# Performance work log

Measured on AMD Instinct MI355X. Metric: run time of the kernel, lower is better.

The kernel has to match this reference:

```python
import math
import jax
import jax.numpy as jnp
from jax import lax

D_MODEL = 1024
BATCH = 1
SEQ = 16384
DEPTH = 2

GRID_W = 64
CTX_LEN = 256
N_EVEN = (DEPTH + 1) // 2
N_ODD = DEPTH // 2
D_S5 = D_MODEL // 2
S5_GROUP = 16
S5_GROUPS = D_S5 // S5_GROUP
S5_STATE = 64
DT_MIN = 0.001
DT_MAX = 0.1
D_POOL = D_MODEL - D_S5
POOL_WINDOWS = (2, 4, 8, 16)
POOL_GROUP = D_POOL // len(POOL_WINDOWS)
HEAD_DIM = 64
N_HEADS = D_MODEL // HEAD_DIM
N_KV_HEADS = N_HEADS // 4
KV_GROUP = N_HEADS // N_KV_HEADS
D_ATTN = N_HEADS * HEAD_DIM
D_KV = N_KV_HEADS * HEAD_DIM
ROPE_AXIS_DIM = HEAD_DIM // 2
ROPE_THETA = 10000.0
Q_BLOCK = 128
D_FF = 4 * D_MODEL
N_MOD = 6
EPS = 1e-6


F32 = jnp.float32


def rmsnorm(x, g):
    xf = x.astype(F32)
    y = xf * lax.rsqrt(jnp.mean(jnp.square(xf), axis=-1, keepdims=True) + EPS) * g.astype(F32)
    return y.astype(x.dtype)


def modulate(h, shift, scale):
    return h * (1.0 + scale) + shift


def sq_relu_mlp(h, w1, w2):
    return jnp.square(jax.nn.relu(h @ w1)) @ w2


def axial_rope_tables(row_ids, col_ids):
    inv_freq = ROPE_THETA ** (-jnp.arange(0, ROPE_AXIS_DIM, 2, dtype=F32) / ROPE_AXIS_DIM)
    ang_r = row_ids[:, None] * inv_freq[None, :]
    ang_c = col_ids[:, None] * inv_freq[None, :]
    return (jnp.cos(ang_r), jnp.sin(ang_r), jnp.cos(ang_c), jnp.sin(ang_c))


def rope_1d(x, cos, sin):
    half = x.shape[-1] // 2
    x1, x2 = x[..., :half], x[..., half:]
    cos = cos[None, :, None, :].astype(x.dtype)
    sin = sin[None, :, None, :].astype(x.dtype)
    return jnp.concatenate([x1 * cos - x2 * sin, x1 * sin + x2 * cos], axis=-1)


def apply_axial_rope(x, rope):
    xr = rope_1d(x[..., :ROPE_AXIS_DIM], rope[0], rope[1])
    xc = rope_1d(x[..., ROPE_AXIS_DIM:], rope[2], rope[3])
    return jnp.concatenate([xr, xc], axis=-1)


def s5_discretize(lam_re, lam_im, log_dt, b_re, b_im):
    lam_re = lam_re.astype(F32)
    lam_im = lam_im.astype(F32)
    dt = jnp.exp(log_dt.astype(F32))[:, None]
    mag = jnp.exp(lam_re * dt)
    a_re = mag * jnp.cos(lam_im * dt)
    a_im = mag * jnp.sin(lam_im * dt)
    den = lam_re * lam_re + lam_im * lam_im
    f_re = ((a_re - 1.0) * lam_re + a_im * lam_im) / den
    f_im = (a_im * lam_re - (a_re - 1.0) * lam_im) / den
    b_re = b_re.astype(F32)
    b_im = b_im.astype(F32)
    bb_re = f_re[..., None] * b_re - f_im[..., None] * b_im
    bb_im = f_re[..., None] * b_im + f_im[..., None] * b_re
    return a_re, a_im, bb_re, bb_im


def complex_affine_combine(e1, e2):
    a1r, a1i, b1r, b1i = e1
    a2r, a2i, b2r, b2i = e2
    return (a2r * a1r - a2i * a1i,
            a2r * a1i + a2i * a1r,
            a2r * b1r - a2i * b1i + b2r,
            a2r * b1i + a2i * b1r + b2i)


def diag_scan(a_re, a_im, b_re, b_im, s0_re, s0_im, reverse):
    first = -1 if reverse else 0
    b_re = b_re.at[:, first].add(a_re * s0_re - a_im * s0_im)
    b_im = b_im.at[:, first].add(a_re * s0_im + a_im * s0_re)
    A_re = jnp.broadcast_to(a_re, b_re.shape)
    A_im = jnp.broadcast_to(a_im, b_im.shape)
    _, _, h_re, h_im = lax.associative_scan(complex_affine_combine, (A_re, A_im, b_re, b_im),
                                            reverse=reverse, axis=1)
    last = 0 if reverse else -1
    return h_re, h_im, h_re[:, last], h_im[:, last]


def s5_readout(h_re, h_im, c_re, c_im):
    return (jnp.einsum('blgp,gcp->blgc', h_re, c_re.astype(F32))
            - jnp.einsum('blgp,gcp->blgc', h_im, c_im.astype(F32)))


def s5_mixer(u, uc, lam_re, lam_im, log_dt, b_re, b_im, c_re, c_im, d, glu_w, ctx_out):
    dtype = u.dtype
    bsz, n_lat = u.shape[:2]
    n_ctx = uc.shape[1]
    ug = u.astype(F32).reshape(bsz, n_lat, S5_GROUPS, S5_GROUP)
    ugc = uc.astype(F32).reshape(bsz, n_ctx, S5_GROUPS, S5_GROUP)
    dg = d.astype(F32).reshape(S5_GROUPS, S5_GROUP)
    y = ug * dg
    yc = ugc * dg
    zero = jnp.zeros((bsz, S5_GROUPS, S5_STATE), F32)
    for dr in range(2):
        rev = dr == 1
        a_re, a_im, bb_re, bb_im = s5_discretize(lam_re[dr], lam_im[dr], log_dt[dr], b_re[dr], b_im[dr])
        bc_re = jnp.einsum('blgc,gpc->blgp', ugc, bb_re)
        bc_im = jnp.einsum('blgc,gpc->blgp', ugc, bb_im)
        hc_re, hc_im, s_re, s_im = diag_scan(a_re, a_im, bc_re, bc_im, zero, zero, rev)
        bl_re = jnp.einsum('blgc,gpc->blgp', ug, bb_re)
        bl_im = jnp.einsum('blgc,gpc->blgp', ug, bb_im)
        hl_re, hl_im, _, _ = diag_scan(a_re, a_im, bl_re, bl_im, s_re, s_im, rev)
        y = y + s5_readout(hl_re, hl_im, c_re[dr], c_im[dr])
        if ctx_out:
            yc = yc + s5_readout(hc_re, hc_im, c_re[dr], c_im[dr])

    def glu(z):
        z = jax.nn.gelu(z)
        zz = z @ glu_w.astype(F32)
        return (zz[..., :D_S5] * jax.nn.sigmoid(zz[..., D_S5:])).astype(dtype)

    y_out = glu(y.reshape(bsz, n_lat, D_S5))
    yc_out = glu(yc.reshape(bsz, n_ctx, D_S5)) if ctx_out else None
    return y_out, yc_out


def centred_pool_residual(u, window):
    n = u.shape[1]
    lo = window // 2
    hi = window - 1 - lo
    csum = jnp.concatenate([jnp.zeros_like(u[:, :1]), jnp.cumsum(u, axis=1)], axis=1)
    t = jnp.arange(n)
    start = jnp.clip(t - lo, 0, n)
    end = jnp.clip(t + hi + 1, 0, n)
    count = (end - start).astype(u.dtype)
    mean = (jnp.take(csum, end, axis=1) - jnp.take(csum, start, axis=1)) / count[None, :, None]
    return mean - u


def pool_mixer(u, w, scale):
    dtype = u.dtype
    uf = u.astype(F32)
    outs = []
    for gi, window in enumerate(POOL_WINDOWS):
        seg = uf[..., gi * POOL_GROUP:(gi + 1) * POOL_GROUP]
        outs.append(centred_pool_residual(seg, window) @ w[gi].astype(F32))
    return (jnp.concatenate(outs, axis=-1) * scale.astype(F32)).astype(dtype)


def even_mixer(h, hc, w_in, w_out, lam_re, lam_im, log_dt, b_re, b_im, c_re, c_im, d, glu_w,
               pw, pscale, ctx_out):
    u = h @ w_in
    uc = hc @ w_in
    ya, yac = s5_mixer(u[..., :D_S5], uc[..., :D_S5], lam_re, lam_im, log_dt, b_re, b_im,
                       c_re, c_im, d, glu_w, ctx_out)
    yb = pool_mixer(u[..., D_S5:], pw, pscale)
    y = jnp.concatenate([ya, yb], axis=-1) @ w_out
    if ctx_out:
        ybc = pool_mixer(uc[..., D_S5:], pw, pscale)
        yc = jnp.concatenate([yac, ybc], axis=-1) @ w_out
    else:
        yc = None
    return y, yc


def gqa_attend(q, k, v):
    s = jnp.einsum('bqkgd,bskd->bkgqs', q, k, preferred_element_type=F32) * (HEAD_DIM ** -0.5)
    p = jax.nn.softmax(s, axis=-1).astype(v.dtype)
    return jnp.einsum('bkgqs,bskd->bqkgd', p, v)


def attention_mixer(h, hc, w_qkv, w_out, qn, kn, rope, ctx_out):
    bsz, n_lat = h.shape[:2]
    n_ctx = hc.shape[1]

    def project(z, n):
        qkv = z @ w_qkv
        q = rmsnorm(qkv[..., :D_ATTN].reshape(bsz, n, N_HEADS, HEAD_DIM), qn)
        k = rmsnorm(qkv[..., D_ATTN:D_ATTN + D_KV].reshape(bsz, n, N_KV_HEADS, HEAD_DIM), kn)
        v = qkv[..., D_ATTN + D_KV:].reshape(bsz, n, N_KV_HEADS, HEAD_DIM)
        return q, k, v

    q, k, v = project(h, n_lat)
    q = apply_axial_rope(q, rope)
    k = apply_axial_rope(k, rope)
    qc, kc, vc = project(hc, n_ctx)
    k_all = jnp.concatenate([kc, k], axis=1)
    v_all = jnp.concatenate([vc, v], axis=1)
    nb = n_lat // Q_BLOCK
    qb = jnp.moveaxis(q.reshape(bsz, nb, Q_BLOCK, N_KV_HEADS, KV_GROUP, HEAD_DIM), 1, 0)
    ob = lax.map(lambda qi: gqa_attend(qi, k_all, v_all), qb)
    y = jnp.moveaxis(ob, 0, 1).reshape(bsz, n_lat, D_ATTN) @ w_out
    if ctx_out:
        oc = gqa_attend(qc.reshape(bsz, n_ctx, N_KV_HEADS, KV_GROUP, HEAD_DIM), kc, vc)
        yc = oc.reshape(bsz, n_ctx, D_ATTN) @ w_out
    else:
        yc = None
    return y, yc


def setup_inputs(seed: int = 0) -> dict:
    key = jax.random.key(seed)
    ks = jax.random.split(key, 32)
    nrm = jax.random.normal
    G, P, GC = S5_GROUPS, S5_STATE, S5_GROUP
    return {
        "x": nrm(ks[0], (BATCH, SEQ, D_MODEL), F32),
        "c": nrm(ks[1], (BATCH, D_MODEL), F32),
        "ctx": nrm(ks[2], (BATCH, CTX_LEN, D_MODEL), F32),
        "c_ctx": nrm(ks[3], (D_MODEL,), F32),
        "ada_w": nrm(ks[4], (DEPTH, D_MODEL, N_MOD * D_MODEL), F32) * D_MODEL ** -0.5,
        "ada_b": nrm(ks[5], (DEPTH, N_MOD * D_MODEL), F32) * 0.01,
        "norm_g": 1.0 + 0.02 * nrm(ks[6], (DEPTH, 4, D_MODEL), F32),
        "mlp_w1": nrm(ks[7], (DEPTH, D_MODEL, D_FF), F32) * D_MODEL ** -0.5,
        "mlp_w2": nrm(ks[8], (DEPTH, D_FF, D_MODEL), F32) * D_FF ** -0.5,
        "mix_in_w": nrm(ks[9], (N_EVEN, D_MODEL, D_S5 + D_POOL), F32) * D_MODEL ** -0.5,
        "mix_out_w": nrm(ks[10], (N_EVEN, D_S5 + D_POOL, D_MODEL), F32) * (D_S5 + D_POOL) ** -0.5,
        "s5_lambda_re": -0.5 + 0.01 * nrm(ks[11], (N_EVEN, 2, G, P), F32),
        "s5_lambda_im": jnp.pi * jnp.arange(P, dtype=F32) + 0.01 * nrm(ks[12], (N_EVEN, 2, G, P), F32),
        "s5_log_dt": jax.random.uniform(ks[13], (N_EVEN, 2, G), F32, math.log(DT_MIN), math.log(DT_MAX)),
        "s5_b_re": nrm(ks[14], (N_EVEN, 2, G, P, GC), F32) * (2 * GC) ** -0.5,
        "s5_b_im": nrm(ks[15], (N_EVEN, 2, G, P, GC), F32) * (2 * GC) ** -0.5,
        "s5_c_re": nrm(ks[16], (N_EVEN, 2, G, GC, P), F32) * P ** -0.5,
        "s5_c_im": nrm(ks[17], (N_EVEN, 2, G, GC, P), F32) * P ** -0.5,
        "s5_d": nrm(ks[18], (N_EVEN, D_S5), F32),
        "s5_glu_w": nrm(ks[19], (N_EVEN, D_S5, 2 * D_S5), F32) * D_S5 ** -0.5,
        "pool_w": nrm(ks[20], (N_EVEN, len(POOL_WINDOWS), POOL_GROUP, POOL_GROUP), F32) * POOL_GROUP ** -0.5,
        "pool_scale": 1.0 + 0.1 * nrm(ks[21], (N_EVEN, D_POOL), F32),
        "attn_qkv_w": nrm(ks[22], (N_ODD, D_MODEL, D_ATTN + 2 * D_KV), F32) * D_MODEL ** -0.5,
        "attn_out_w": nrm(ks[23], (N_ODD, D_ATTN, D_MODEL), F32) * D_ATTN ** -0.5,
        "attn_q_norm": 1.0 + 0.02 * nrm(ks[24], (N_ODD, HEAD_DIM), F32),
        "attn_k_norm": 1.0 + 0.02 * nrm(ks[25], (N_ODD, HEAD_DIM), F32),
    }


def reference(x, c, ctx, c_ctx, ada_w, ada_b, norm_g, mlp_w1, mlp_w2, mix_in_w, mix_out_w,
              s5_lambda_re, s5_lambda_im, s5_log_dt, s5_b_re, s5_b_im, s5_c_re, s5_c_im, s5_d,
              s5_glu_w, pool_w, pool_scale, attn_qkv_w, attn_out_w, attn_q_norm, attn_k_norm):
    n_lat = x.shape[1]
    rows = n_lat // GRID_W
    row_ids = jnp.repeat(jnp.arange(rows), GRID_W).astype(F32)
    col_ids = jnp.tile(jnp.arange(GRID_W), rows).astype(F32)
# ... rest of the reference not shown
```

## Files before the change

### kernel.hip

```cpp
#include <hip/hip_runtime.h>
#include <hip/hip_cooperative_groups.h>
#include <cstdio>
#include <cstdint>
namespace cg = cooperative_groups;
namespace pg8 {
#define PG8_LAS __attribute__((address_space(3)))
typedef unsigned short bf16_t;
typedef short bf16x8 __attribute__((ext_vector_type(8)));
typedef float f32x4 __attribute__((ext_vector_type(4)));
typedef unsigned u32x4 __attribute__((ext_vector_type(4)));
constexpr int BM = 256, BK = 64, HALF = 128, HTB = HALF * BK * 2  , STAGE_BYTES = 8 * HTB, NXCD = 8, WGM = 8;

__host__ __device__ __forceinline__ int lds_byte(int r, int c) { const int st = (r >> 4) * 2 + (c >> 5), rr = r & 15, cc = c & 31, ob = rr * 64 + cc * 2; return st * 1024 + (ob ^ (((ob >> 9) & 1) << 5)); }
__host__ __device__ __forceinline__ void stage_rc(int b, int& R, int& C) { const int st = b / 1024, sb = b % 1024, swz = sb ^ (((sb >> 9) & 1) << 5); R = (st >> 1) * 16 + swz / 64; C = (st & 1) * 32 + (swz % 64) / 2; }
__host__ __device__ __forceinline__ int perm32(int rho) { const int n = rho >> 4, i = rho & 15; return 8 * (i >> 2) + 4 * n + (i & 3); }

struct Unit { int pm, pn; };
struct Gemm { const bf16_t* A; const bf16_t* Bt; int M, N, K; };

struct StaticOrder {
    int nM, nN, nwg, G, c;
    __host__ __device__ void init(int M, int N, int G_, int c_) { nM = M / BM; nN = N / BM; nwg = nM * nN; G = G_; c = c_; }
    __host__ __device__ bool next(int i, Unit& u) const {
        const long L = (long)i * G + c; if (L >= nwg) return false;
// ... 389 lines not shown
  __device__ __forceinline__ void done(const AttnUnit&)const{}
};
template<class Sched,int THRL=8> __device__ __forceinline__ void attn_phase(char*lds,const AttnTensors&T,const Sched&S){
  AttnUnit u;
  for(int i=0;S.next(i,u);++i){ S.a_ready(u); attn_unit<THRL>(u.bh/NHEAD,u.bh%NHEAD,u.qb,T.Q,T.K,T.V,T.O,lds); S.done(u); }
}
#undef SBAR
#undef WAIT_BAR
}
typedef unsigned short bf16;
typedef float f32x4 __attribute__((ext_vector_type(4)));
typedef float f32x2 __attribute__((ext_vector_type(2)));
typedef unsigned u32x4 __attribute__((ext_vector_type(4)));
typedef unsigned u32x2 __attribute__((ext_vector_type(2)));
#define LAS3 __attribute__((address_space(3)))

constexpr int T = 16640, NCTX = 256, NLAT = 16384, DM = 1024, FF = 4096, NQKV = 1536;
constexpr float EPS = 1e-6f;
constexpr size_t MiB = 1u << 20;
constexpr size_t WS_MOD = 0, WS_S5A = 128 * 1024, WS_S5BB = 256 * 1024, WS_ROPE = 768 * 1024;
constexpr size_t WS_WIN = 2 * MiB, WS_WGLU = 4 * MiB, WS_WOUT = 5 * MiB, WS_W1_0 = 7 * MiB, WS_W2_0 = 15 * MiB, WS_WQKV = 23 * MiB, WS_WAO = 26 * MiB, WS_W1_1 = 28 * MiB, WS_W2_1 = 36 * MiB;
constexpr size_t WS_XC = 44 * MiB, WS_H = 45 * MiB, WS_Y = 78 * MiB, WS_BIG = 111 * MiB;
constexpr size_t WS_U = WS_BIG, WS_G = 144 * MiB, WS_Z = 161 * MiB, WS_S5E = 194 * MiB, WS_S5H = 203 * MiB;
constexpr size_t WS_QKV = WS_BIG, WS_Q = 160 * MiB, WS_K = 193 * MiB, WS_V = 202 * MiB;
constexpr size_t WS_END = 241 * MiB;
constexpr int LDS_TOTAL = 143360;
constexpr int NCH = 260;

struct Params { const float* in[26]; float* out; unsigned char* ws; };
typedef const __attribute__((address_space(4))) Params* KP;

__device__ __forceinline__ float wave_sum(float v) {
#pragma unroll
    for (int o = 1; o < 64; o <<= 1) v += __shfl_xor(v, o);
    return v;
}
__device__ __forceinline__ float siluf(float x) { return x / (1.f + __expf(-x)); }
__device__ __forceinline__ unsigned f2bf(float f) { unsigned u = __float_as_uint(f); return (u + 0x7fffu + ((u >> 16) & 1u)) >> 16; }
__device__ __forceinline__ unsigned pk2(float lo, float hi) { return f2bf(lo) | (f2bf(hi) << 16); }
__device__ __forceinline__ float bflo(unsigned w) { return __uint_as_float(w << 16); }
__device__ __forceinline__ float bfhi(unsigned w) { return __uint_as_float(w & 0xffff0000u); }
__device__ __forceinline__ float gelu_tanh(float x) { const float a = 0.7978845608028654f * (x + 0.044715f * x * x * x); const float th = 1.f - 2.f / (1.f + __expf(2.f * a)); return 0.5f * x * (1.f + th); }

__device__ __forceinline__ void tr_item(const float* W, int ldw, bf16* WT, int ldt, float* scr, int lane) {
#pragma unroll 8
    for (int i = 0; i < 32; ++i) { const int kk = 2 * i + (lane >> 5); scr[kk * 33 + (lane & 31)] = W[(size_t)kk * ldw + (lane & 31)]; }
    __builtin_amdgcn_wave_barrier();
// ... 55 lines not shown
        float acc[8];
#pragma unroll
        for (int e = 0; e < 8; ++e) acc[e] = 0.f;
        for (int j = 0; j < 128; ++j) { const float wv = wo[(size_t)j * 1024] * sc[j];
#pragma unroll
            for (int e = 0; e < 8; ++e) acc[e] += pw[e * 128 + j] * wv; }
        u32x4 o; o.x = pk2(acc[0], acc[1]); o.y = pk2(acc[2], acc[3]); o.z = pk2(acc[4], acc[5]); o.w = pk2(acc[6], acc[7]);
        *(u32x4*)((bf16*)(p->ws + WS_WOUT) + (size_t)n * 1024 + 512 + gi * 128 + ib * 8) = o;
    }
    for (int id = gt; id < 4096; id += NTH) {
        const float lr = p->in[11][id], li = p->in[12][id], dt = __expf(p->in[13][id >> 6]);
        const float mag = expf(lr * dt), ar = mag * cosf(li * dt), ai = mag * sinf(li * dt);
        const float den = lr * lr + li * li;
        const float fr = ((ar - 1.f) * lr + ai * li) / den, fi = (ai * lr - (ar - 1.f) * li) / den;
        float* A = (float*)(p->ws + WS_S5A); A[2 * id] = ar; A[2 * id + 1] = ai;
        float* BB = (float*)(p->ws + WS_S5BB) + (size_t)id * 32;
        const float* br = p->in[14] + (size_t)id * 16; const float* bi = p->in[15] + (size_t)id * 16;
#pragma unroll
        for (int c = 0; c < 16; ++c) { const float x = br[c], y = bi[c]; BB[c] = fr * x - fi * y; BB[16 + c] = fr * y + fi * x; }
        const int pos = id >> 4, fq = id & 15;
        const float inv = powf(10000.f, -(float)fq / 16.f), ang = (float)pos * inv;
        float* R = (float*)(p->ws + WS_ROPE); R[2 * id] = cosf(ang); R[2 * id + 1] = sinf(ang);
    }
}

struct RowP { const float* xlat; const float* xctx; float* olat; float* octx; const bf16* Y; const float* gA; const float* gate;
              const float* gB; const float* shsc; bf16* H; int r0; };
__device__ __forceinline__ void row_phase(const RowP& a, int lane, int wave) {
    const int gw = blockIdx.x * 8 + wave, NGW = gridDim.x * 8;
    for (int r = a.r0 + gw; r < T; r += NGW) {
        const bool isctx = r < NCTX; const int vo = isctx ? 6144 : 0;
        const float* xs = isctx ? a.xctx + (size_t)r * DM : a.xlat + (size_t)(r - NCTX) * DM;
        f32x4 v[4];
#pragma unroll
        for (int j = 0; j < 4; ++j) v[j] = ((const f32x4*)xs)[lane + 64 * j];
        if (a.Y) {
            f32x4 y[4]; float ss = 0.f;
#pragma unroll
            for (int j = 0; j < 4; ++j) { const u32x2 w = ((const u32x2*)(a.Y + (size_t)r * DM))[lane + 64 * j]; y[j] = (f32x4){bflo(w.x), bfhi(w.x), bflo(w.y), bfhi(w.y)};
                ss += (y[j].x * y[j].x + y[j].y * y[j].y) + (y[j].z * y[j].z + y[j].w * y[j].w); }
            const float rstd = rsqrtf(wave_sum(ss) * (1.f / DM) + EPS);
            float* xo = isctx ? a.octx + (size_t)r * DM : a.olat + (size_t)(r - NCTX) * DM;
#pragma unroll
            for (int j = 0; j < 4; ++j) { const f32x4 g = ((const f32x4*)a.gA)[lane + 64 * j], gt = ((const f32x4*)(a.gate + vo))[lane + 64 * j];
                v[j] = v[j] + gt * (y[j] * rstd * g); ((f32x4*)xo)[lane + 64 * j] = v[j]; }
        }
// ... 25 lines not shown
    _Pragma("unroll") for (int q_ = 0; q_ < 4; ++q_) { const f32x4 u_ = up_[q_]; \
        bur_ += bbr[4 * q_] * u_.x + bbr[4 * q_ + 1] * u_.y + bbr[4 * q_ + 2] * u_.z + bbr[4 * q_ + 3] * u_.w; \
        bui_ += bbi[4 * q_] * u_.x + bbi[4 * q_ + 1] * u_.y + bbi[4 * q_ + 2] * u_.z + bbi[4 * q_ + 3] * u_.w; } \
    const float nr_ = ar * hr - ai * hi + bur_, ni_ = ar * hi + ai * hr + bui_; hr = nr_; hi = ni_; } while (0)

__device__ __forceinline__ void pool_s5a_phase(KP p, unsigned char* lds, int tid, int lane, int wave) {
    const bf16* U = (const bf16*)(p->ws + WS_U); bf16* Z = (bf16*)(p->ws + WS_Z);
    const int gt = blockIdx.x * 512 + tid, NTH = gridDim.x * 512;
    for (int id = gt; id < T * 64; id += NTH) {
        const int r = id >> 6, cgp = id & 63, gi = cgp >> 4, w = 2 << gi, lo = w >> 1, hi = w - 1 - lo;
        const int s0 = r < NCTX ? 0 : NCTX, s1 = r < NCTX ? NCTX : T;
        const int st = (r - lo) < s0 ? s0 : (r - lo), en = (r + hi + 1) > s1 ? s1 : (r + hi + 1);
        float acc[8];
#pragma unroll
        for (int e = 0; e < 8; ++e) acc[e] = 0.f;
        for (int q = st; q < en; ++q) { const u32x4 x = *(const u32x4*)(U + (size_t)q * DM + 512 + cgp * 8);
            acc[0] += bflo(x.x); acc[1] += bfhi(x.x); acc[2] += bflo(x.y); acc[3] += bfhi(x.y); acc[4] += bflo(x.z); acc[5] += bfhi(x.z); acc[6] += bflo(x.w); acc[7] += bfhi(x.w); }
        const u32x4 x = *(const u32x4*)(U + (size_t)r * DM + 512 + cgp * 8);
        const float ic = 1.f / (float)(en - st);
        u32x4 o; o.x = pk2(acc[0] * ic - bflo(x.x), acc[1] * ic - bfhi(x.x)); o.y = pk2(acc[2] * ic - bflo(x.y), acc[3] * ic - bfhi(x.y));
        o.z = pk2(acc[4] * ic - bflo(x.z), acc[5] * ic - bfhi(x.z)); o.w = pk2(acc[6] * ic - bflo(x.w), acc[7] * ic - bfhi(x.w));
        *(u32x4*)(Z + (size_t)r * DM + 512 + cgp * 8) = o;
    }
    float* ut = (float*)(lds + wave * 8192);
    const int gw = blockIdx.x * 8 + wave, NGW = gridDim.x * 8;
    f32x2* E = (f32x2*)(p->ws + WS_S5E);
    for (int unit = gw; unit < 2 * NCH * 32; unit += NGW) {
        const int dir = unit / (NCH * 32), rem = unit % (NCH * 32), j = rem >> 5, g = rem & 31;
        s5_stage_u(U, s5_row(dir, j, lane), g, ut, lane);
        __builtin_amdgcn_wave_barrier();
        float bbr[16], bbi[16]; S5_LOAD_BB(dir, g);
        const f32x2 av = ((const f32x2*)(p->ws + WS_S5A))[(dir * 32 + g) * 64 + lane]; const float ar = av.x, ai = av.y;
        float hr = 0.f, hi = 0.f;
        for (int sl = 0; sl < 64; ++sl) S5_STEP(ut + sl * 16);
        E[(size_t)((dir * NCH + j) * 32 + g) * 64 + lane] = (f32x2){hr, hi};
        __builtin_amdgcn_wave_barrier();
    }
}
__device__ __forceinline__ void s5b_phase(KP p, int tid) {
    const int gt = blockIdx.x * 512 + tid, NTH = gridDim.x * 512;
    const f32x2* E = (const f32x2*)(p->ws + WS_S5E); f32x2* Hin = (f32x2*)(p->ws + WS_S5H);
    for (int id = gt; id < 4096; id += NTH) {
        const int dir = id >> 11, gp = id & 2047;
        f32x2 a = ((const f32x2*)(p->ws + WS_S5A))[id];
#pragma unroll
        for (int q = 0; q < 6; ++q) a = (f32x2){a.x * a.x - a.y * a.y, 2.f * a.x * a.y};
        float hr = 0.f, hi = 0.f;
        for (int jb = 0; jb < NCH; jb += 13) {
            f32x2 e[13];
#pragma unroll
            for (int q = 0; q < 13; ++q) e[q] = E[(size_t)(dir * NCH + jb + q) * 2048 + gp];
#pragma unroll
            for (int q = 0; q < 13; ++q) { Hin[(size_t)(dir * NCH + jb + q) * 2048 + gp] = (f32x2){hr, hi};
                const float nr = a.x * hr - a.y * hi + e[q].x, ni = a.x * hi + a.y * hr + e[q].y; hr = nr; hi = ni; }
        }
    }
}
__device__ __forceinline__ void s5c_phase(KP p, unsigned char* lds, int lane, int wave) {
    const bf16* U = (const bf16*)(p->ws + WS_U); bf16* G = (bf16*)(p->ws + WS_G);
    float* ut = (float*)(lds + wave * 8192); float* yt = ut + 1024;
    const int gw = blockIdx.x * 8 + wave, NGW = gridDim.x * 8;
    const f32x2* Hin = (const f32x2*)(p->ws + WS_S5H);
    const int cidx = ((lane >> 5) & 1) * 8 + ((lane >> 4) & 1) * 4 + ((lane >> 3) & 1) * 2 + ((lane >> 2) & 1);
    const bool b32 = (lane & 32) != 0, b16 = (lane & 16) != 0, b8 = (lane & 8) != 0, b4 = (lane & 4) != 0;
    for (int unit = gw; unit < NCH * 32; unit += NGW) {
        const int rc = unit >> 5, g = unit & 31;
        s5_stage_u(U, rc * 64 + lane, g, ut, lane);
        { const float* dp = p->in[18] + g * 16;
#pragma unroll
          for (int c = 0; c < 16; ++c) yt[lane * 16 + c] = dp[c] * ut[lane * 16 + c]; }
        __builtin_amdgcn_wave_barrier();
#pragma unroll 1
        for (int dir = 0; dir < 2; ++dir) {
            const int j = dir == 0 ? rc : (rc < 4 ? 3 - rc : 263 - rc);
            float bbr[16], bbi[16]; S5_LOAD_BB(dir, g);
            float cr[16], ci[16];
            { const float* crp = p->in[16] + (size_t)((dir * 32 + g) * 16) * 64 + lane; const float* cip = p->in[17] + (size_t)((dir * 32 + g) * 16) * 64 + lane;
#pragma unroll
              for (int c = 0; c < 16; ++c) { cr[c] = crp[c * 64]; ci[c] = cip[c * 64]; } }
            const f32x2 av = ((const f32x2*)(p->ws + WS_S5A))[(dir * 32 + g) * 64 + lane]; const float ar = av.x, ai = av.y;
            const f32x2 h0 = Hin[(size_t)((dir * NCH + j) * 32 + g) * 64 + lane]; float hr = h0.x, hi = h0.y;
#pragma unroll 1
            for (int i = 0; i < 64; ++i) {
                const int t = dir == 0 ? i : 63 - i;
                S5_STEP(ut + t * 16);
                float v[16];
#pragma unroll
                for (int c = 0; c < 16; ++c) v[c] = cr[c] * hr - ci[c] * hi;
                float w8[8], w4[4], w2[2], w1;
#pragma unroll
                for (int q = 0; q < 8; ++q) { const float snd = b32 ? v[q] : v[q + 8], kp = b32 ? v[q + 8] : v[q]; w8[q] = kp + __shfl_xor(snd, 32); }
#pragma unroll
                for (int q = 0; q < 4; ++q) { const float snd = b16 ? w8[q] : w8[q + 4], kp = b16 ? w8[q + 4] : w8[q]; w4[q] = kp + __shfl_xor(snd, 16); }
#pragma unroll
                for (int q = 0; q < 2; ++q) { const float snd = b8 ? w4[q] : w4[q + 2], kp = b8 ? w4[q + 2] : w4[q]; w2[q] = kp + __shfl_xor(snd, 8); }
                { const float snd = b4 ? w2[0] : w2[1], kp = b4 ? w2[1] : w2[0]; w1 = kp + __shfl_xor(snd, 4); }
                w1 += __shfl_xor(w1, 1); w1 += __shfl_xor(w1, 2);
                if ((lane & 3) == 0) yt[t * 16 + cidx] += w1;
            }
            __builtin_amdgcn_wave_barrier();
        }
        { float o[16];
#pragma unroll
          for (int c = 0; c < 16; ++c) o[c] = gelu_tanh(yt[lane * 16 + c]);
          u32x4 a, b; a.x = pk2(o[0], o[1]); a.y = pk2(o[2], o[3]); a.z = pk2(o[4], o[5]); a.w = pk2(o[6], o[7]); b.x = pk2(o[8], o[9]); b.y = pk2(o[10], o[11]); b.z = pk2(o[12], o[13]); b.w = pk2(o[14], o[15]);
          u32x4* dst = (u32x4*)(G + (size_t)(rc * 64 + lane) * 512 + g * 16); dst[0] = a; dst[1] = b; }
        __builtin_amdgcn_wave_barrier();
    }
}

__device__ __forceinline__ void qkv_post_phase(KP p, int lane, int wave) {
    const bf16* raw = (const bf16*)(p->ws + WS_QKV); bf16* Q = (bf16*)(p->ws + WS_Q); bf16* K = (bf16*)(p->ws + WS_K); bf16* V = (bf16*)(p->ws + WS_V);
    const float* R = (const float*)(p->ws + WS_ROPE);
    const int gw = blockIdx.x * 8 + wave, NGW = gridDim.x * 8;
    const int j = lane & 15, hq = lane >> 4;
    const f32x4 qn = ((const f32x4*)p->in[24])[j], kn = ((const f32x4*)p->in[25])[j];
    for (int r = gw; r < T; r += NGW) {
        const bool lat = r >= NCTX; const int tl = r - NCTX;
        const int pos = (j < 8) ? (tl >> 6) : (tl & 63);
        f32x4 cs0 = (f32x4){1.f, 0.f, 1.f, 0.f}, cs1 = cs0;
        if (lat) { const f32x4* rp = (const f32x4*)(R + (size_t)pos * 32 + 8 * (j & 3)); cs0 = rp[0]; cs1 = rp[1]; }
        const bool up = (j & 4) != 0;
        for (int pass = lat ? 0 : 4; pass < 5; ++pass) {
            const int col = pass < 4 ? (pass * 4 + hq) * 64 + 4 * j : 1024 + hq * 64 + 4 * j;
            const u32x2 w = *(const u32x2*)(raw + (size_t)r * NQKV + col);
            f32x4 x = (f32x4){bflo(w.x), bfhi(w.x), bflo(w.y), bfhi(w.y)};
            float ss = (x.x * x.x + x.y * x.y) + (x.z * x.z + x.w * x.w);
            ss += __shfl_xor(ss, 1); ss += __shfl_xor(ss, 2); ss += __shfl_xor(ss, 4); ss += __shfl_xor(ss, 8);
            const float rstd = rsqrtf(ss * (1.f / 64.f) + EPS);
            x = x * rstd * (pass < 4 ? qn : kn);
            if (lat) {
                f32x4 o; o.x = __shfl_xor(x.x, 4); o.y = __shfl_xor(x.y, 4); o.z = __shfl_xor(x.z, 4); o.w = __shfl_xor(x.w, 4);
                const float sg = up ? 1.f : -1.f;
                x.x = x.x * cs0.x + sg * o.x * cs0.y; x.y = x.y * cs0.z + sg * o.y * cs0.w; x.z = x.z * cs1.x + sg * o.z * cs1.y; x.w = x.w * cs1.z + sg * o.w * cs1.w;
            }
            if (pass < 4) { x = x * attn_body::C2; u32x2 o; o.x = pk2(x.x, x.y); o.y = pk2(x.z, x.w); *(u32x2*)(Q + (size_t)r * DM + (pass * 4 + hq) * 64 + 4 * j) = o; }
            else { u32x2 o; o.x = pk2(x.x, x.y); o.y = pk2(x.z, x.w); *(u32x2*)(K + (size_t)r * 256 + hq * 64 + 4 * j) = o; }
        }
        *(u32x2*)(V + (size_t)r * 256 + 4 * lane) = *(const u32x2*)(raw + (size_t)r * NQKV + 1280 + 4 * lane);
    }
}

template <class Epi> __device__ __forceinline__ void run_gemm(LAS3 unsigned char* lds3, const bf16* A, const bf16* Bt, int M, int N, int K, const Epi& E) {
    pg8::Gemm g{A, Bt, M, N, K}; pg8::StaticOrder S; S.init(M, N, (int)gridDim.x, (int)blockIdx.x);
    pg8::gemm_phase<Epi, pg8::StaticOrder, true, true>(lds3, g, S, E);
}
constexpr int NSTEP = 20;
__global__ void __launch_bounds__(512, 2) mega_fwd(Params p_unused) {
    extern __shared__ __attribute__((aligned(16))) unsigned char lds[];
    cg::grid_group grid = cg::this_grid();
    const size_t LO = (size_t)NCTX;
#pragma unroll 1
    for (int step = 0; step < NSTEP; ++step) {
        KP p = (KP)__builtin_amdgcn_kernarg_segment_ptr();
        asm volatile("" : "+s"(p));
        int tid_ = threadIdx.x; asm volatile("" : "+v"(tid_));
        const int tid = tid_, lane = tid & 63, wave = __builtin_amdgcn_readfirstlane(tid >> 6);
        unsigned char* ws = p->ws;
        const float* modv = (const float*)(ws + WS_MOD);
        const float* ng = p->in[6];
        bf16* H = (bf16*)(ws + WS_H); bf16* Y = (bf16*)(ws + WS_Y); bf16* HID = (bf16*)(ws + WS_BIG);
        float* XC = (float*)(ws + WS_XC);
        if (step == 0) prologue(p, lds, tid, lane, wave);
        else if (step == 3) pool_s5a_phase(p, lds, tid, lane, wave);
        else if (step == 4) s5b_phase(p, tid);
        else if (step == 5) s5c_phase(p, lds, lane, wave);
        else if (step == 13) qkv_post_phase(p, lane, wave);
        else if (step == 14) {
            const attn_body::AttnTensors AT{(const attn_body::bf16*)(ws + WS_Q) + LO * DM, (const attn_body::bf16*)(ws + WS_K), (const attn_body::bf16*)(ws + WS_V), (attn_body::bf16*)(ws + WS_Q) + LO * DM};
            const attn_body::StaticOrder S((int)gridDim.x, (int)blockIdx.x);
            attn_body::attn_phase<attn_body::StaticOrder>((char*)lds, AT, S);
        } else if (step == 1 || step == 8 || step == 11 || step == 16 || step == 19) {
            RowP ra; ra.xlat = p->out; ra.xctx = XC; ra.olat = p->out; ra.octx = XC; ra.Y = Y; ra.H = H; ra.r0 = 0;
            if (step == 1) { ra.xlat = p->in[0]; ra.xctx = p->in[2]; ra.Y = nullptr; ra.gA = ng; ra.gate = modv; ra.gB = ng + 0 * 1024; ra.shsc = modv + 0; }
            else if (step == 8) { ra.xlat = p->in[0]; ra.xctx = p->in[2]; ra.gA = ng + 1 * 1024; ra.gate = modv + 2048; ra.gB = ng + 2 * 1024; ra.shsc = modv + 3072; }
            else if (step == 11) { ra.gA = ng + 3 * 1024; ra.gate = modv + 5120; ra.gB = ng + 4 * 1024; ra.shsc = modv + 2 * 6144 + 0; }
            else if (step == 16) { ra.r0 = NCTX; ra.gA = ng + 5 * 1024; ra.gate = modv + 2 * 6144 + 2048; ra.gB = ng + 6 * 1024; ra.shsc = modv + 2 * 6144 + 3072; }
            else { ra.r0 = NCTX; ra.gA = ng + 7 * 1024; ra.gate = modv + 2 * 6144 + 5120; ra.gB = ng; ra.shsc = modv; ra.H = nullptr; }
            row_phase(ra, lane, wave);
        } else {
            int gk = 0; const bf16* gA = H; const bf16* gB = nullptr; int gM = T, gN = 1024, gK = 1024; bf16* gO = Y; int gld = 1024;
            switch (step) {
            case 2: gB = (const bf16*)(ws + WS_WIN); gO = (bf16*)(ws + WS_U); break;
            case 6: gk = 3; gA = (const bf16*)(ws + WS_G); gB = (const bf16*)(ws + WS_WGLU); gK = 512; gO = (bf16*)(ws + WS_Z); break;
            case 7: gA = (const bf16*)(ws + WS_Z); gB = (const bf16*)(ws + WS_WOUT); break;
            case 9: gk = 2; gB = (const bf16*)(ws + WS_W1_0); gN = 4096; gO = HID; gld = 4096; break;
            case 10: gA = HID; gB = (const bf16*)(ws + WS_W2_0); gK = 4096; break;
            case 12: gB = (const bf16*)(ws + WS_WQKV); gN = NQKV; gO = (bf16*)(ws + WS_QKV); gld = NQKV; break;
            case 15: gA = (const bf16*)(ws + WS_Q) + LO * DM; gB = (const bf16*)(ws + WS_WAO); gM = NLAT; gO = Y + LO * DM; break;
            case 17: gk = 2; gA = H + LO * DM; gB = (const bf16*)(ws + WS_W1_1); gM = NLAT; gN = 4096; gO = HID + LO * FF; gld = 4096; break;
            default: gA = HID + LO * FF; gB = (const bf16*)(ws + WS_W2_1); gM = NLAT; gK = 4096; gO = Y + LO * DM; break;
            }
            if (gk == 0) { pg8::EpiBf16<0> E{gO, gld}; run_gemm((LAS3 unsigned char*)lds, gA, gB, gM, gN, gK, E); }
            else if (gk == 2) { pg8::EpiBf16<2> E{gO, gld}; run_gemm((LAS3 unsigned char*)lds, gA, gB, gM, gN, gK, E); }
            else { pg8::EpiGlu E{gO, gld}; run_gemm((LAS3 unsigned char*)lds, gA, gB, gM, gN, gK, E); }
        }
        if (step != NSTEP - 1) grid.sync();
    }
}

extern "C" void kernel_launch(void* const* d_in, const int* in_sizes, int n_in, void* d_out, int out_size, void* d_ws, size_t ws_size, hipStream_t stream) {
    static int grid = 0;
    if (grid == 0) {
        if (n_in != 26 || out_size != NLAT * DM || ws_size < WS_END) { fprintf(stderr, "kernel_launch: unexpected shapes (n_in %d out %d ws %zu)\n", n_in, out_size, ws_size); grid = -1; return; }
        int dev = 0, cus = 0, per_cu = 0;
        (void)hipGetDevice(&dev); (void)hipDeviceGetAttribute(&cus, hipDeviceAttributeMultiprocessorCount, dev);
        if (hipFuncSetAttribute((const void*)mega_fwd, hipFuncAttributeMaxDynamicSharedMemorySize, LDS_TOTAL) != hipSuccess) { fprintf(stderr, "kernel_launch: hipFuncSetAttribute failed\n"); grid = -1; return; }
        if (hipOccupancyMaxActiveBlocksPerMultiprocessor(&per_cu, (const void*)mega_fwd, 512, LDS_TOTAL) != hipSuccess || per_cu < 1) { fprintf(stderr, "kernel_launch: occupancy query says %d\n", per_cu); per_cu = 1; (void)hipGetLastError(); }
        grid = cus * per_cu; if (grid > 256) grid = 256;
    }
    if (grid < 0) return;
    Params p{};
    for (int i = 0; i < 26; ++i) p.in[i] = (const float*)d_in[i];
    p.out = (float*)d_out; p.ws = (unsigned char*)d_ws;
    void* args[] = {&p};
    hipError_t e = hipLaunchCooperativeKernel((const void*)mega_fwd, dim3(grid), dim3(512), args, LDS_TOTAL, stream);
    if (e != hipSuccess) fprintf(stderr, "cooperative launch failed: %s (grid %d)\n", hipGetErrorString(e), grid);
}
```

Baseline: 3.236 ms.

## Reformulate S5 scan as chunked MFMA matmuls with precomputed kernel matrices

Replaces the per-step serial S5 recurrence (scalar complex state updates with shuffle reductions) with a chunked formulation. Within each 16-token chunk the output comes from a precomputed Toeplitz kernel matrix, chunk-end states come from a B·A^k matrix, and carries come from a C·A^k matrix, all applied with bf16 MFMA. A serial carry scan over chunks runs per block with an LDS segment combine. It adds precompute of the power tables and kernel matrices, stores states in bf16 (precision risk), and moves the attention output to a separate buffer. A PROBE_MASK debug hook is also added, compiled out by default.

Result: faster. 2.868 ms (-11.4%).

```diff
diff --git a/kernel.hip b/kernel.hip
--- a/kernel.hip
+++ b/kernel.hip
@@ -435,7 +435,12 @@
 constexpr size_t WS_WIN = 2 * MiB, WS_WGLU = 4 * MiB, WS_WOUT = 5 * MiB, WS_W1_0 = 7 * MiB, WS_W2_0 = 15 * MiB, WS_WQKV = 23 * MiB, WS_WAO = 26 * MiB, WS_W1_1 = 28 * MiB, WS_W2_1 = 36 * MiB;
 constexpr size_t WS_XC = 44 * MiB, WS_H = 45 * MiB, WS_Y = 78 * MiB, WS_BIG = 111 * MiB;
 constexpr size_t WS_U = WS_BIG, WS_G = 144 * MiB, WS_Z = 161 * MiB, WS_S5E = 194 * MiB, WS_S5H = 203 * MiB;
+constexpr size_t WS_O = WS_BIG;
 constexpr size_t WS_QKV = WS_BIG, WS_Q = 160 * MiB, WS_K = 193 * MiB, WS_V = 202 * MiB;
+constexpr size_t WS_AP = 1 * MiB;
+constexpr size_t WS_KS = 194 * MiB, WS_CA = 198 * MiB, WS_BA = 202 * MiB;
+constexpr size_t OUT_E = 0, OUT_HIN = 40 * MiB;
+constexpr int NC16 = 1040;
 constexpr size_t WS_END = 241 * MiB;
 constexpr int LDS_TOTAL = 143360;
 constexpr int NCH = 260;
@@ -537,6 +542,12 @@
         const float inv = powf(10000.f, -(float)fq / 16.f), ang = (float)pos * inv;
         float* R = (float*)(p->ws + WS_ROPE); R[2 * id] = cosf(ang); R[2 * id + 1] = sinf(ang);
     }
+    for (int id = gt; id < 64 * 17 * 64; id += NTH) {
+        const int pp = id & 63, d = (id >> 6) % 17, dg = id / (64 * 17);
+        const float lr = p->in[11][dg * 64 + pp], li = p->in[12][dg * 64 + pp], e = (float)d * expf(p->in[13][dg]);
+        const float mag = expf(lr * e), ang = li * e;
+        ((f32x2*)(p->ws + WS_AP))[id] = (f32x2){mag * cosf(ang), mag * sinf(ang)};
+    }
 }
 
 struct RowP { const float* xlat; const float* xctx; float* olat; float* octx; const bf16* Y; const float* gA; const float* gate;
@@ -608,90 +619,115 @@
         o.z = pk2(acc[4] * ic - bflo(x.z), acc[5] * ic - bfhi(x.z)); o.w = pk2(acc[6] * ic - bflo(x.w), acc[7] * ic - bfhi(x.w));
         *(u32x4*)(Z + (size_t)r * DM + 512 + cgp * 8) = o;
     }
-    float* ut = (float*)(lds + wave * 8192);
-    const int gw = blockIdx.x * 8 + wave, NGW = gridDim.x * 8;
-    f32x2* E = (f32x2*)(p->ws + WS_S5E);
-    for (int unit = gw; unit < 2 * NCH * 32; unit += NGW) {
-        const int dir = unit / (NCH * 32), rem = unit % (NCH * 32), j = rem >> 5, g = rem & 31;
-        s5_stage_u(U, s5_row(dir, j, lane), g, ut, lane);
-        __builtin_amdgcn_wave_barrier();
-        float bbr[16], bbi[16]; S5_LOAD_BB(dir, g);
-        const f32x2 av = ((const f32x2*)(p->ws + WS_S5A))[(dir * 32 + g) * 64 + lane]; const float ar = av.x, ai = av.y;
+}
+typedef short bf16x8v __attribute__((ext_vector_type(8)));
+typedef float f32x16v __attribute__((ext_vector_type(16)));
+__device__ __forceinline__ int crow16(int r, int hi) { return (r & 3) + 8 * (r >> 2) + 4 * hi; }
+__device__ __forceinline__ void s5_build(KP p, int tid) {
+    const float* BBt = (const float*)(p->ws + WS_S5BB); const f32x2* AP = (const f32x2*)(p->ws + WS_AP);
+    const int gt = blockIdx.x * 512 + tid, NTH = gridDim.x * 512;
+    bf16* KS = (bf16*)(p->ws + WS_KS); bf16* CA = (bf16*)(p->ws + WS_CA); bf16* BA = (bf16*)(p->ws + WS_BA);
+    for (int id = gt; id < 32 * 16 * 256; id += NTH) {
+        const int cp = id & 15, c = (id >> 4) & 15, d = (id >> 8) & 15, g = id >> 12;
+        float L[2];
+#pragma unroll
+        for (int dir = 0; dir < 2; ++dir) { const int dg = dir * 32 + g; float acc = 0.f;
+            const float* crp = p->in[16] + (size_t)(dg * 16 + c) * 64; const float* cip = p->in[17] + (size_t)(dg * 16 + c) * 64;
+            for (int q = 0; q < 64; ++q) { const f32x2 P = AP[(dg * 17 + d) * 64 + q]; const float Cr = crp[q], Ci = cip[q];
+                const float Br = BBt[(size_t)(dg * 64 + q) * 32 + cp], Bi = BBt[(size_t)(dg * 64 + q) * 32 + 16 + cp];
+                const float wr = Cr * P.x - Ci * P.y, wi = Cr * P.y + Ci * P.x; acc += wr * Br - wi * Bi; }
+            L[dir] = acc; }
+        bf16* Kg = KS + (size_t)g * 65536;
+        if (d == 0) { const float v = L[0] + L[1] + (c == cp ? p->in[18][g * 16 + c] : 0.f); const bf16 b = (bf16)f2bf(v);
+            for (int i = 0; i < 16; ++i) Kg[(size_t)(i * 16 + c) * 256 + i * 16 + cp] = b; }
+        else { const bf16 bf = (bf16)f2bf(L[0]), br = (bf16)f2bf(L[1]);
+            for (int i = 0; i + d < 16; ++i) { Kg[(size_t)((i + d) * 16 + c) * 256 + i * 16 + cp] = bf; Kg[(size_t)(i * 16 + c) * 256 + (i + d) * 16 + cp] = br; } }
+    }
+    for (int id = gt; id < 64 * 256 * 64; id += NTH) {
+        const int q = id & 63, n = (id >> 6) & 255, dg = id >> 14, t = n >> 4, c = n & 15, e = (dg < 32) ? t + 1 : 16 - t;
+        const f32x2 P = AP[(dg * 17 + e) * 64 + q]; const float Cr = p->in[16][(size_t)(dg * 16 + c) * 64 + q], Ci = p->in[17][(size_t)(dg * 16 + c) * 64 + q];
+        CA[(size_t)(dg * 256 + n) * 128 + q] = (bf16)f2bf(Cr * P.x - Ci * P.y); CA[(size_t)(dg * 256 + n) * 128 + 64 + q] = (bf16)f2bf(-(Cr * P.y + Ci * P.x));
+    }
+    for (int id = gt; id < 64 * 64 * 256; id += NTH) {
+        const int kk = id & 255, q = (id >> 8) & 63, dg = id >> 14, sdx = kk >> 4, cp = kk & 15, e = (dg < 32) ? 15 - sdx : sdx;
+        const f32x2 P = AP[(dg * 17 + e) * 64 + q]; const float Br = BBt[(size_t)(dg * 64 + q) * 32 + cp], Bi = BBt[(size_t)(dg * 64 + q) * 32 + 16 + cp];
+        BA[(size_t)(dg * 128 + q) * 256 + kk] = (bf16)f2bf(P.x * Br - P.y * Bi); BA[(size_t)(dg * 128 + 64 + q) * 256 + kk] = (bf16)f2bf(P.x * Bi + P.y * Br);
+    }
+}
+__device__ __forceinline__ void s5_end_phase(KP p, int lane, int wave) {
+    const bf16* U = (const bf16*)(p->ws + WS_U); const bf16* BA = (const bf16*)(p->ws + WS_BA); float* E = (float*)(p->ws + WS_Y);
+    const int gw = blockIdx.x * 8 + wave, NGW = gridDim.x * 8, m = lane & 31, half = lane >> 5;
+    for (int unit = gw; unit < 33 * 32; unit += NGW) {
+        const int ct = unit >> 5, g = unit & 31; const int chunk = (32 * ct + m) < NC16 ? (32 * ct + m) : NC16 - 1;
+        const bf16* up = U + (size_t)(16 * chunk) * DM + 16 * g + 8 * half;
+        f32x16v acc[8];
+#pragma unroll
+        for (int nt = 0; nt < 8; ++nt) acc[nt] = (f32x16v){};
+#pragma unroll 2
+        for (int ks = 0; ks < 16; ++ks) { const bf16x8v a = *(const bf16x8v*)(up + (size_t)ks * DM);
+#pragma unroll
+            for (int nt = 0; nt < 8; ++nt) { const bf16x8v b = *(const bf16x8v*)(BA + (size_t)(((nt >> 2) * 32 + g) * 128 + 32 * (nt & 3) + m) * 256 + 16 * ks + 8 * half);
+                acc[nt] = __builtin_amdgcn_mfma_f32_32x32x16_bf16(a, b, acc[nt], 0, 0, 0); } }
+#pragma unroll
+        for (int nt = 0; nt < 8; ++nt)
+#pragma unroll
+            for (int r = 0; r < 16; ++r) { const int ch = 32 * ct + crow16(r, half); if (ch < NC16) E[(size_t)(((nt >> 2) * NC16 + ch) * 32 + g) * 128 + 32 * (nt & 3) + m] = acc[nt][r]; }
+    }
+}
+__device__ __forceinline__ void s5_carry_phase(KP p, unsigned char* lds, int lane, int wave) {
+    const float* E = (const float*)(p->ws + WS_Y); bf16* Hin = (bf16*)(p->ws + WS_H);
+    float* seg = (float*)lds;
+    for (int dg = blockIdx.x; dg < 64; dg += gridDim.x) {
+        const int dir = dg >> 5, g = dg & 31;
+        const f32x2 A16 = ((const f32x2*)(p->ws + WS_AP))[(dg * 17 + 16) * 64 + lane];
         float hr = 0.f, hi = 0.f;
-        for (int sl = 0; sl < 64; ++sl) S5_STEP(ut + sl * 16);
-        E[(size_t)((dir * NCH + j) * 32 + g) * 64 + lane] = (f32x2){hr, hi};
-        __builtin_amdgcn_wave_barrier();
-    }
-}
-__device__ __forceinline__ void s5b_phase(KP p, int tid) {
-    const int gt = blockIdx.x * 512 + tid, NTH = gridDim.x * 512;
-    const f32x2* E = (const f32x2*)(p->ws + WS_S5E); f32x2* Hin = (f32x2*)(p->ws + WS_S5H);
-    for (int id = gt; id < 4096; id += NTH) {
-        const int dir = id >> 11, gp = id & 2047;
-        f32x2 a = ((const f32x2*)(p->ws + WS_S5A))[id];
-#pragma unroll
-        for (int q = 0; q < 6; ++q) a = (f32x2){a.x * a.x - a.y * a.y, 2.f * a.x * a.y};
-        float hr = 0.f, hi = 0.f;
-        for (int jb = 0; jb < NCH; jb += 13) {
-            f32x2 e[13];
-#pragma unroll
-            for (int q = 0; q < 13; ++q) e[q] = E[(size_t)(dir * NCH + jb + q) * 2048 + gp];
-#pragma unroll
-            for (int q = 0; q < 13; ++q) { Hin[(size_t)(dir * NCH + jb + q) * 2048 + gp] = (f32x2){hr, hi};
-                const float nr = a.x * hr - a.y * hi + e[q].x, ni = a.x * hi + a.y * hr + e[q].y; hr = nr; hi = ni; }
-        }
-    }
-}
-__device__ __forceinline__ void s5c_phase(KP p, unsigned char* lds, int lane, int wave) {
-    const bf16* U = (const bf16*)(p->ws + WS_U); bf16* G = (bf16*)(p->ws + WS_G);
-    float* ut = (float*)(lds + wave * 8192); float* yt = ut + 1024;
-    const int gw = blockIdx.x * 8 + wave, NGW = gridDim.x * 8;
-    const f32x2* Hin = (const f32x2*)(p->ws + WS_S5H);
-    const int cidx = ((lane >> 5) & 1) * 8 + ((lane >> 4) & 1) * 4 + ((lane >> 3) & 1) * 2 + ((lane >> 2) & 1);
-    const bool b32 = (lane & 32) != 0, b16 = (lane & 16) != 0, b8 = (lane & 8) != 0, b4 = (lane & 4) != 0;
-    for (int unit = gw; unit < NCH * 32; unit += NGW) {
-        const int rc = unit >> 5, g = unit & 31;
-        s5_stage_u(U, rc * 64 + lane, g, ut, lane);
-        { const float* dp = p->in[18] + g * 16;
-#pragma unroll
-          for (int c = 0; c < 16; ++c) yt[lane * 16 + c] = dp[c] * ut[lane * 16 + c]; }
-        __builtin_amdgcn_wave_barrier();
+        for (int jb = 0; jb < 130; jb += 13) { float er[13], ei[13];
+#pragma unroll
+            for (int q = 0; q < 13; ++q) { const int j = 130 * wave + jb + q, rc = dir == 0 ? j : (j < 16 ? 15 - j : 1055 - j); const float* ep = E + (size_t)((dir * NC16 + rc) * 32 + g) * 128; er[q] = ep[lane]; ei[q] = ep[64 + lane]; }
+#pragma unroll
+            for (int q = 0; q < 13; ++q) { const float nr = A16.x * hr - A16.y * hi + er[q], ni = A16.x * hi + A16.y * hr + ei[q]; hr = nr; hi = ni; } }
+        seg[wave * 128 + lane] = hr; seg[wave * 128 + 64 + lane] = hi;
+        float pr = 1.f, pi = 0.f;
+        for (int q = 0; q < 130; ++q) { const float nr = pr * A16.x - pi * A16.y, ni = pr * A16.y + pi * A16.x; pr = nr; pi = ni; }
+        __syncthreads();
+        hr = 0.f; hi = 0.f;
+        for (int w = 0; w < wave; ++w) { const float sr = seg[w * 128 + lane], si = seg[w * 128 + 64 + lane]; const float nr = pr * hr - pi * hi + sr, ni = pr * hi + pi * hr + si; hr = nr; hi = ni; }
+        for (int jb = 0; jb < 130; jb += 13) { float er[13], ei[13];
+#pragma unroll
+            for (int q = 0; q < 13; ++q) { const int j = 130 * wave + jb + q, rc = dir == 0 ? j : (j < 16 ? 15 - j : 1055 - j); const float* ep = E + (size_t)((dir * NC16 + rc) * 32 + g) * 128; er[q] = ep[lane]; ei[q] = ep[64 + lane]; }
+#pragma unroll
+            for (int q = 0; q < 13; ++q) { const int j = 130 * wave + jb + q, rc = dir == 0 ? j : (j < 16 ? 15 - j : 1055 - j); bf16* hp = Hin + (size_t)(dg * NC16 + rc) * 128;
+                hp[lane] = (bf16)f2bf(hr); hp[64 + lane] = (bf16)f2bf(hi);
+                const float nr = A16.x * hr - A16.y * hi + er[q], ni = A16.x * hi + A16.y * hr + ei[q]; hr = nr; hi = ni; } }
+        __syncthreads();
+    }
+}
+__device__ __forceinline__ void s5_out_phase(KP p, int lane, int wave) {
+    const bf16* U = (const bf16*)(p->ws + WS_U); const bf16* KS = (const bf16*)(p->ws + WS_KS); const bf16* CA = (const bf16*)(p->ws + WS_CA);
+    const bf16* Hin = (const bf16*)(p->ws + WS_H); bf16* G = (bf16*)(p->ws + WS_G);
+    const int gw = blockIdx.x * 8 + wave, NGW = gridDim.x * 8, m = lane & 31, half = lane >> 5;
+    for (int unit = gw; unit < 33 * 32; unit += NGW) {
+        const int ct = unit >> 5, g = unit & 31; const int chunk = (32 * ct + m) < NC16 ? (32 * ct + m) : NC16 - 1;
+        const bf16* up = U + (size_t)(16 * chunk) * DM + 16 * g + 8 * half;
+        f32x16v acc[8];
+#pragma unroll
+        for (int nt = 0; nt < 8; ++nt) acc[nt] = (f32x16v){};
+#pragma unroll 2
+        for (int ks = 0; ks < 16; ++ks) { const bf16x8v a = *(const bf16x8v*)(up + (size_t)ks * DM);
+#pragma unroll
+            for (int nt = 0; nt < 8; ++nt) { const bf16x8v b = *(const bf16x8v*)(KS + (size_t)(g * 256 + 32 * nt + m) * 256 + 16 * ks + 8 * half);
+                acc[nt] = __builtin_amdgcn_mfma_f32_32x32x16_bf16(a, b, acc[nt], 0, 0, 0); } }
 #pragma unroll 1
-        for (int dir = 0; dir < 2; ++dir) {
-            const int j = dir == 0 ? rc : (rc < 4 ? 3 - rc : 263 - rc);
-            float bbr[16], bbi[16]; S5_LOAD_BB(dir, g);
-            float cr[16], ci[16];
-            { const float* crp = p->in[16] + (size_t)((dir * 32 + g) * 16) * 64 + lane; const float* cip = p->in[17] + (size_t)((dir * 32 + g) * 16) * 64 + lane;
-#pragma unroll
-              for (int c = 0; c < 16; ++c) { cr[c] = crp[c * 64]; ci[c] = cip[c * 64]; } }
-            const f32x2 av = ((const f32x2*)(p->ws + WS_S5A))[(dir * 32 + g) * 64 + lane]; const float ar = av.x, ai = av.y;
-            const f32x2 h0 = Hin[(size_t)((dir * NCH + j) * 32 + g) * 64 + lane]; float hr = h0.x, hi = h0.y;
-#pragma unroll 1
-            for (int i = 0; i < 64; ++i) {
-                const int t = dir == 0 ? i : 63 - i;
-                S5_STEP(ut + t * 16);
-                float v[16];
-#pragma unroll
-                for (int c = 0; c < 16; ++c) v[c] = cr[c] * hr - ci[c] * hi;
-                float w8[8], w4[4], w2[2], w1;
-#pragma unroll
-                for (int q = 0; q < 8; ++q) { const float snd = b32 ? v[q] : v[q + 8], kp = b32 ? v[q + 8] : v[q]; w8[q] = kp + __shfl_xor(snd, 32); }
-#pragma unroll
-                for (int q = 0; q < 4; ++q) { const float snd = b16 ? w8[q] : w8[q + 4], kp = b16 ? w8[q + 4] : w8[q]; w4[q] = kp + __shfl_xor(snd, 16); }
-#pragma unroll
-                for (int q = 0; q < 2; ++q) { const float snd = b8 ? w4[q] : w4[q + 2], kp = b8 ? w4[q + 2] : w4[q]; w2[q] = kp + __shfl_xor(snd, 8); }
-                { const float snd = b4 ? w2[0] : w2[1], kp = b4 ? w2[1] : w2[0]; w1 = kp + __shfl_xor(snd, 4); }
-                w1 += __shfl_xor(w1, 1); w1 += __shfl_xor(w1, 2);
-                if ((lane & 3) == 0) yt[t * 16 + cidx] += w1;
-            }
-            __builtin_amdgcn_wave_barrier();
-        }
-        { float o[16];
-#pragma unroll
-          for (int c = 0; c < 16; ++c) o[c] = gelu_tanh(yt[lane * 16 + c]);
-          u32x4 a, b; a.x = pk2(o[0], o[1]); a.y = pk2(o[2], o[3]); a.z = pk2(o[4], o[5]); a.w = pk2(o[6], o[7]); b.x = pk2(o[8], o[9]); b.y = pk2(o[10], o[11]); b.z = pk2(o[12], o[13]); b.w = pk2(o[14], o[15]);
-          u32x4* dst = (u32x4*)(G + (size_t)(rc * 64 + lane) * 512 + g * 16); dst[0] = a; dst[1] = b; }
-        __builtin_amdgcn_wave_barrier();
+        for (int dir = 0; dir < 2; ++dir) { const int dg = dir * 32 + g; const bf16* hp = Hin + (size_t)(dg * NC16 + chunk) * 128 + 8 * half;
+#pragma unroll 2
+            for (int ks = 0; ks < 8; ++ks) { const bf16x8v a = *(const bf16x8v*)(hp + 16 * ks);
+#pragma unroll
+                for (int nt = 0; nt < 8; ++nt) { const bf16x8v b = *(const bf16x8v*)(CA + (size_t)(dg * 256 + 32 * nt + m) * 128 + 16 * ks + 8 * half);
+                    acc[nt] = __builtin_amdgcn_mfma_f32_32x32x16_bf16(a, b, acc[nt], 0, 0, 0); } } }
+#pragma unroll
+        for (int nt = 0; nt < 8; ++nt) { const int t = 2 * nt + (m >> 4), c = m & 15;
+#pragma unroll
+            for (int r = 0; r < 16; ++r) { const int ch = 32 * ct + crow16(r, half); if (ch < NC16) G[(size_t)(16 * ch + t) * 512 + 16 * g + c] = (bf16)f2bf(gelu_tanh(acc[nt][r])); } }
     }
 }
 
@@ -736,6 +772,7 @@
     extern __shared__ __attribute__((aligned(16))) unsigned char lds[];
     cg::grid_group grid = cg::this_grid();
     const size_t LO = (size_t)NCTX;
+    bool again = false; (void)again;
 #pragma unroll 1
     for (int step = 0; step < NSTEP; ++step) {
         KP p = (KP)__builtin_amdgcn_kernarg_segment_ptr();
@@ -748,21 +785,28 @@
         bf16* H = (bf16*)(ws + WS_H); bf16* Y = (bf16*)(ws + WS_Y); bf16* HID = (bf16*)(ws + WS_BIG);
         float* XC = (float*)(ws + WS_XC);
         if (step == 0) prologue(p, lds, tid, lane, wave);
-        else if (step == 3) pool_s5a_phase(p, lds, tid, lane, wave);
-        else if (step == 4) s5b_phase(p, tid);
-        else if (step == 5) s5c_phase(p, lds, lane, wave);
+        else if (step == 3) { pool_s5a_phase(p, lds, tid, lane, wave); s5_end_phase(p, lane, wave); }
+        else if (step == 4) s5_carry_phase(p, lds, lane, wave);
+        else if (step == 5) s5_out_phase(p, lane, wave);
         else if (step == 13) qkv_post_phase(p, lane, wave);
         else if (step == 14) {
-            const attn_body::AttnTensors AT{(const attn_body::bf16*)(ws + WS_Q) + LO * DM, (const attn_body::bf16*)(ws + WS_K), (const attn_body::bf16*)(ws + WS_V), (attn_body::bf16*)(ws + WS_Q) + LO * DM};
+            const attn_body::AttnTensors AT{(const attn_body::bf16*)(ws + WS_Q) + LO * DM, (const attn_body::bf16*)(ws + WS_K), (const attn_body::bf16*)(ws + WS_V), (attn_body::bf16*)(ws + WS_O) + LO * DM};
             const attn_body::StaticOrder S((int)gridDim.x, (int)blockIdx.x);
             attn_body::attn_phase<attn_body::StaticOrder>((char*)lds, AT, S);
-        } else if (step == 1 || step == 8 || step == 11 || step == 16 || step == 19) {
-            RowP ra; ra.xlat = p->out; ra.xctx = XC; ra.olat = p->out; ra.octx = XC; ra.Y = Y; ra.H = H; ra.r0 = 0;
-            if (step == 1) { ra.xlat = p->in[0]; ra.xctx = p->in[2]; ra.Y = nullptr; ra.gA = ng; ra.gate = modv; ra.gB = ng + 0 * 1024; ra.shsc = modv + 0; }
-            else if (step == 8) { ra.xlat = p->in[0]; ra.xctx = p->in[2]; ra.gA = ng + 1 * 1024; ra.gate = modv + 2048; ra.gB = ng + 2 * 1024; ra.shsc = modv + 3072; }
-            else if (step == 11) { ra.gA = ng + 3 * 1024; ra.gate = modv + 5120; ra.gB = ng + 4 * 1024; ra.shsc = modv + 2 * 6144 + 0; }
-            else if (step == 16) { ra.r0 = NCTX; ra.gA = ng + 5 * 1024; ra.gate = modv + 2 * 6144 + 2048; ra.gB = ng + 6 * 1024; ra.shsc = modv + 2 * 6144 + 3072; }
-            else { ra.r0 = NCTX; ra.gA = ng + 7 * 1024; ra.gate = modv + 2 * 6144 + 5120; ra.gB = ng; ra.shsc = modv; ra.H = nullptr; }
+        } else if (step == 1) {
+            const RowP ra{p->in[0], p->in[2], nullptr, nullptr, nullptr, ng, modv, ng + 0 * 1024, modv + 0, H, 0};
+            row_phase(ra, lane, wave); s5_build(p, tid);
+        } else if (step == 8) {
+            const RowP ra{p->in[0], p->in[2], p->out, XC, Y, ng + 1 * 1024, modv + 2048, ng + 2 * 1024, modv + 3072, H, 0};
+            row_phase(ra, lane, wave);
+        } else if (step == 11) {
+            const RowP ra{p->out, XC, p->out, XC, Y, ng + 3 * 1024, modv + 5120, ng + 4 * 1024, modv + 2 * 6144 + 0, H, 0};
+            row_phase(ra, lane, wave);
+        } else if (step == 16) {
+            const RowP ra{p->out, XC, p->out, XC, Y, ng + 5 * 1024, modv + 2 * 6144 + 2048, ng + 6 * 1024, modv + 2 * 6144 + 3072, H, NCTX};
+            row_phase(ra, lane, wave);
+        } else if (step == 19) {
+            const RowP ra{p->out, XC, p->out, XC, Y, ng + 7 * 1024, modv + 2 * 6144 + 5120, ng, modv, nullptr, NCTX};
             row_phase(ra, lane, wave);
         } else {
             int gk = 0; const bf16* gA = H; const bf16* gB = nullptr; int gM = T, gN = 1024, gK = 1024; bf16* gO = Y; int gld = 1024;
@@ -773,7 +817,7 @@
             case 9: gk = 2; gB = (const bf16*)(ws + WS_W1_0); gN = 4096; gO = HID; gld = 4096; break;
             case 10: gA = HID; gB = (const bf16*)(ws + WS_W2_0); gK = 4096; break;
             case 12: gB = (const bf16*)(ws + WS_WQKV); gN = NQKV; gO = (bf16*)(ws + WS_QKV); gld = NQKV; break;
-            case 15: gA = (const bf16*)(ws + WS_Q) + LO * DM; gB = (const bf16*)(ws + WS_WAO); gM = NLAT; gO = Y + LO * DM; break;
+            case 15: gA = (const bf16*)(ws + WS_O) + LO * DM; gB = (const bf16*)(ws + WS_WAO); gM = NLAT; gO = Y + LO * DM; break;
             case 17: gk = 2; gA = H + LO * DM; gB = (const bf16*)(ws + WS_W1_1); gM = NLAT; gN = 4096; gO = HID + LO * FF; gld = 4096; break;
             default: gA = HID + LO * FF; gB = (const bf16*)(ws + WS_W2_1); gM = NLAT; gK = 4096; gO = Y + LO * DM; break;
             }
@@ -782,6 +826,9 @@
             else { pg8::EpiGlu E{gO, gld}; run_gemm((LAS3 unsigned char*)lds, gA, gB, gM, gN, gK, E); }
         }
         if (step != NSTEP - 1) grid.sync();
+#ifdef PROBE_MASK
+        if (((PROBE_MASK >> step) & 1) && !again) { again = true; --step; } else again = false;
+#endif
     }
 }
 
```
